# Performance work log

Hardware: AMD Instinct MI355X
Metric: run time of the kernel (lower is better)

Reference implementation:

```python
import jax, jax.numpy as jnp
from jax import lax

D_MODEL = 1024
BATCH = 16
SEQ = 256
DEPTH = 1
DEC_BATCH = 8
DEC_SEQ = 2048
PAST_LEN = 512

GRID_W = 64
EPS = 1e-6
MLA_HEADS = 8
MLA_NOPE = 64
MLA_ROPE = 32
MLA_V = 64
Q_LORA = 256
KV_LORA = 128
ROPE_BASE = 10000.0
ATTN_BLOCK = 128
RET_HEADS = 4
RET_DK = 128
RET_DV = 128
RET_CHUNK = 64
MIX_A = MLA_HEADS * MLA_V
MIX_B = RET_HEADS * RET_DV
IN_SIZES = (Q_LORA, KV_LORA, MLA_ROPE, RET_HEADS * RET_DK, RET_HEADS * RET_DK, MIX_B, MIX_B, D_MODEL, D_MODEL)
D_IN = Q_LORA + KV_LORA + MLA_ROPE + 2 * RET_HEADS * RET_DK + 2 * MIX_B + 2 * D_MODEL
PEER_HEADS = 8
PEER_DQ = 256
N_KEYS = 128
N_EXPERTS = N_KEYS * N_KEYS
PEER_TOPK = 16
PEER_BLOCK = 128


def _split(a, sizes):
    out = []
    start = 0
    for s in sizes:
        out.append(a[..., start:start + s])
        start += s
    return out


def _rmsnorm(x, g):
    xf = x.astype(jnp.float32)
    xf = xf * lax.rsqrt(jnp.mean(xf * xf, axis=-1, keepdims=True) + EPS)
    return xf.astype(x.dtype) * g


def _modulate(h, shift, scale):
    return h * (1 + scale) + shift


def _rope_2d(x):
    T = x.shape[1]
    rows = T // GRID_W
    row = jnp.repeat(jnp.arange(rows, dtype=jnp.float32), GRID_W)
    col = jnp.tile(jnp.arange(GRID_W, dtype=jnp.float32), rows)
    nf = MLA_ROPE // 4
    freqs = jnp.power(ROPE_BASE, -jnp.arange(nf, dtype=jnp.float32) / nf)
    ang = jnp.concatenate([row[:, None] * freqs, col[:, None] * freqs], axis=-1)
    ang = ang.reshape((T,) + (1,) * (x.ndim - 3) + (MLA_ROPE // 2,))
    cos = jnp.cos(ang).astype(x.dtype)
    sin = jnp.sin(ang).astype(x.dtype)
    x1, x2 = x[..., :MLA_ROPE // 2], x[..., MLA_ROPE // 2:]
    return jnp.concatenate([x1 * cos - x2 * sin, x1 * sin + x2 * cos], axis=-1)


def _project(h, w_in, q_norm, kv_norm, w_uq):
    B, T, _ = h.shape
    cq, ckv, kr, rq, rk, rv, rg, ga, gb = _split(h @ w_in, IN_SIZES)
    q = (_rmsnorm(cq, q_norm) @ w_uq).reshape(B, T, MLA_HEADS, MLA_NOPE + MLA_ROPE)
    qn, qr = q[..., :MLA_NOPE], q[..., MLA_NOPE:]
    ckv = _rmsnorm(ckv, kv_norm)
    rq = rq.reshape(B, T, RET_HEADS, RET_DK)
    rk = rk.reshape(B, T, RET_HEADS, RET_DK) * (RET_DK ** -0.5)
    rv = rv.reshape(B, T, RET_HEADS, RET_DV)
    return qn, qr, ckv, kr, rq, rk, rv, rg, ga, gb


def _expand_kv(ckv, w_ukv):
    B, T, _ = ckv.shape
    kv = (ckv @ w_ukv).reshape(B, T, MLA_HEADS, MLA_NOPE + MLA_V)
    return kv[..., :MLA_NOPE], kv[..., MLA_NOPE:]


def _mla_attend(q_nope, q_rope, k_nope, k_rope, v):
    B, Tq, H, _ = q_nope.shape
    nb = Tq // ATTN_BLOCK
    scale = (MLA_NOPE + MLA_ROPE) ** -0.5

    def block(qs):
        qn, qr = qs
        s = jnp.einsum('bqhd,bkhd->bhqk', qn, k_nope) + jnp.einsum('bqhr,bkr->bhqk', qr, k_rope)
        p = jax.nn.softmax(s.astype(jnp.float32) * scale, axis=-1).astype(v.dtype)
        return jnp.einsum('bhqk,bkhd->bqhd', p, v)

    qb = lambda a: jnp.moveaxis(a.reshape(B, nb, ATTN_BLOCK, H, a.shape[-1]), 1, 0)
    out = lax.map(block, (qb(q_nope), qb(q_rope)))
    return jnp.moveaxis(out, 0, 1).reshape(B, Tq, H * MLA_V)


def _retention_dir(q, k, v, decay_logit, s0):
    B, T, H, dk = q.shape
    dv = v.shape[-1]
    C = RET_CHUNK
    n = T // C
    lg = jax.nn.log_sigmoid(decay_logit.astype(jnp.float32))[:, None]
    idx = jnp.arange(C, dtype=jnp.float32)
    diff = idx[:, None] - idx[None, :]
    dmat = jnp.where(diff >= 0, jnp.exp(lg[:, :, None] * jnp.maximum(diff, 0.0)), 0.0)
    q_dec = jnp.exp(lg * (idx + 1.0)).T
    k_dec = jnp.exp(lg * (C - 1.0 - idx)).T
    c_dec = jnp.exp(lg[:, 0] * C)
    chunks = lambda a: jnp.moveaxis(a.astype(jnp.float32).reshape(B, n, C, H, a.shape[-1]), 1, 0)

    def step(S, inp):
        qc, kc, vc = inp
        sc = jnp.einsum('bihd,bjhd->bhij', qc, kc) * dmat
        intra = jnp.einsum('bhij,bjhe->bihe', sc, vc)
        cross = jnp.einsum('bihd,bhde->bihe', qc * q_dec[None, :, :, None], S)
        S_new = S * c_dec[None, :, None, None] + jnp.einsum('bjhd,bjhe->bhde', kc * k_dec[None, :, :, None], vc)
        return S_new, intra + cross

    S_fin, out = lax.scan(step, s0.astype(jnp.float32), (chunks(q), chunks(k), chunks(v)))
    out = jnp.moveaxis(out, 0, 1).reshape(B, T, H, dv)
    return out, S_fin.astype(s0.dtype)


def _retention(rq, rk, rv, rg, logit_f, logit_b, s0_f, s0_b, gn):
    y_f, s_f = _retention_dir(rq, rk, rv, logit_f, s0_f)
    y_b, s_b = _retention_dir(jnp.flip(rq, 1), jnp.flip(rk, 1), jnp.flip(rv, 1), logit_b, s0_b)
    y = y_f + jnp.flip(y_b, 1)
    mu = jnp.mean(y, axis=-1, keepdims=True)
    var = jnp.mean(jnp.square(y - mu), axis=-1, keepdims=True)
    y = ((y - mu) * lax.rsqrt(var + EPS)).astype(rv.dtype)
    B, T = y.shape[0], y.shape[1]
    y = y.reshape(B, T, MIX_B) * gn
    return jax.nn.silu(rg) * y, s_f, s_b


def _merge(attn, ret, ga, gb, w_up_a, w_up_b, w_o):
    return (jax.nn.sigmoid(ga) * (attn @ w_up_a) + jax.nn.sigmoid(gb) * (ret @ w_up_b)) @ w_o


def _peer(h, wq, keys1, keys2, u_tab, v_tab):
    B, T, D = h.shape
    xb_all = h.reshape(-1, PEER_BLOCK, D)

    def block(xb):
        q = (xb @ wq).reshape(PEER_BLOCK, PEER_HEADS, PEER_DQ)
        q1, q2 = q[..., :PEER_DQ // 2], q[..., PEER_DQ // 2:]
        s1 = jnp.einsum('nhd,hkd->nhk', q1, keys1).astype(jnp.float32)
        s2 = jnp.einsum('nhd,hkd->nhk', q2, keys2).astype(jnp.float32)
        v1, i1 = lax.top_k(s1, PEER_TOPK)
        v2, i2 = lax.top_k(s2, PEER_TOPK)
        cand = (v1[..., :, None] + v2[..., None, :]).reshape(PEER_BLOCK, PEER_HEADS, PEER_TOPK * PEER_TOPK)
        vals, ci = lax.top_k(cand, PEER_TOPK)
        e = jnp.take_along_axis(i1, ci // PEER_TOPK, axis=-1) * N_KEYS + jnp.take_along_axis(i2, ci % PEER_TOPK, axis=-1)
        g = jax.nn.softmax(vals, axis=-1).astype(xb.dtype)
        a = jax.nn.gelu(jnp.einsum('nd,nhkd->nhk', xb, u_tab[e]))
        return jnp.einsum('nhk,nhkd->nd', g * a, v_tab[e])

    return lax.map(block, xb_all).reshape(B, T, D)


def setup_inputs(seed: int = 0) -> dict:
    key = jax.random.key(seed)
    ks = iter(jax.random.split(key, 40))
    nrm = lambda shape, s: s * jax.random.normal(next(ks), shape, jnp.float32)
    ones = lambda shape: 1.0 + nrm(shape, 0.01)
    base_logit = jnp.log(jnp.exp2(5.0 + jnp.arange(RET_HEADS, dtype=jnp.float32)) - 1.0)
    return {
        'x_prompt': nrm((BATCH, SEQ, D_MODEL), 1.0),
        'x_sample': nrm((DEC_BATCH, DEC_SEQ, D_MODEL), 1.0),
        'c': nrm((DEC_BATCH, D_MODEL), 1.0),
        'cache_ckv': nrm((DEC_BATCH, DEPTH, PAST_LEN, KV_LORA), 1.0),
        'cache_krope': nrm((DEC_BATCH, DEPTH, PAST_LEN, MLA_ROPE), 1.0),
        'state_ret_fwd': nrm((DEC_BATCH, DEPTH, RET_HEADS, RET_DK, RET_DV), 0.5),
        'state_ret_bwd': nrm((DEC_BATCH, DEPTH, RET_HEADS, RET_DK, RET_DV), 0.5),
        'c_ctx': nrm((D_MODEL,), 1.0),
        'w_mod': nrm((DEPTH, D_MODEL, 6 * D_MODEL), 0.5 * D_MODEL ** -0.5),
        'b_mod': nrm((DEPTH, 6 * D_MODEL), 0.01),
        'norm_mix': ones((DEPTH, D_MODEL)),
        'norm_ffn': ones((DEPTH, D_MODEL)),
        'norm_final': ones((D_MODEL,)),
        'w_in': nrm((DEPTH, D_MODEL, D_IN), D_MODEL ** -0.5),
        'q_norm': ones((DEPTH, Q_LORA)),
        'kv_norm': ones((DEPTH, KV_LORA)),
        'w_uq': nrm((DEPTH, Q_LORA, MLA_HEADS * (MLA_NOPE + MLA_ROPE)), Q_LORA ** -0.5),
        'w_ukv': nrm((DEPTH, KV_LORA, MLA_HEADS * (MLA_NOPE + MLA_V)), KV_LORA ** -0.5),
        'ret_logit_fwd': base_logit[None, :] + nrm((DEPTH, RET_HEADS), 0.01),
        'ret_logit_bwd': base_logit[None, :] + nrm((DEPTH, RET_HEADS), 0.01),
        'ret_gn': ones((DEPTH, MIX_B)),
        'w_up_a': nrm((DEPTH, MIX_A, D_MODEL), MIX_A ** -0.5),
        'w_up_b': nrm((DEPTH, MIX_B, D_MODEL), MIX_B ** -0.5),
        'w_o': nrm((DEPTH, D_MODEL, D_MODEL), D_MODEL ** -0.5),
        'peer_wq': nrm((DEPTH, D_MODEL, PEER_HEADS * PEER_DQ), D_MODEL ** -0.5),
        'peer_keys1': nrm((DEPTH, PEER_HEADS, N_KEYS, PEER_DQ // 2), (PEER_DQ // 2) ** -0.5),
        'peer_keys2': nrm((DEPTH, PEER_HEADS, N_KEYS, PEER_DQ // 2), (PEER_DQ // 2) ** -0.5),
        'peer_u': nrm((DEPTH, N_EXPERTS, D_MODEL), D_MODEL ** -0.5),
        'peer_v': nrm((DEPTH, N_EXPERTS, D_MODEL), 0.1),
    }


def reference(x_prompt, x_sample, c, cache_ckv, cache_krope, state_ret_fwd, state_ret_bwd, c_ctx,
              w_mod, b_mod, norm_mix, norm_ffn, norm_final, w_in, q_norm, kv_norm, w_uq, w_ukv,
              ret_logit_fwd, ret_logit_bwd, ret_gn, w_up_a, w_up_b, w_o,
              peer_wq, peer_keys1, peer_keys2, peer_u, peer_v):
    xp, xs = x_prompt, x_sample
    new_ckv, new_kr, new_sf, new_sb = [], [], [], []
    for l in range(DEPTH):
        mod_c = jax.nn.silu(c_ctx) @ w_mod[l] + b_mod[l]
        mod_s = (jax.nn.silu(c) @ w_mod[l] + b_mod[l])[:, None, :]
        sh1c, sc1c, g1c, sh2c, sc2c, g2c = _split(mod_c, (D_MODEL,) * 6)
        sh1s, sc1s, g1s, sh2s, sc2s, g2s = _split(mod_s, (D_MODEL,) * 6)

        h = _modulate(_rmsnorm(xp, norm_mix[l]), sh1c, sc1c)
        qn, qr, ckv, kr, rq, rk, rv, rg, ga, gb = _project(h, w_in[l], q_norm[l], kv_norm[l], w_uq[l])
        kn, v = _expand_kv(ckv, w_ukv[l])
        attn = _mla_attend(qn, qr, kn, kr, v)
        zero = jnp.zeros((xp.shape[0], RET_HEADS, RET_DK, RET_DV), xp.dtype)
        ret, sf, sb = _retention(rq, rk, rv, rg, ret_logit_fwd[l], ret_logit_bwd[l], zero, zero, ret_gn[l])
        xp = xp + g1c * _merge(attn, ret, ga, gb, w_up_a[l], w_up_b[l], w_o[l])
        h = _modulate(_rmsnorm(xp, norm_ffn[l]), sh2c, sc2c)
        xp = xp + g2c * _peer(h, peer_wq[l], peer_keys1[l], peer_keys2[l], peer_u[l], peer_v[l])
        new_ckv.append(ckv)
        new_kr.append(kr)
        new_sf.append(sf)
        new_sb.append(sb)

        h = _modulate(_rmsnorm(xs, norm_mix[l]), sh1s, sc1s)
        qn, qr, ckv_s, kr_s, rq, rk, rv, rg, ga, gb = _project(h, w_in[l], q_norm[l], kv_norm[l], w_uq[l])
        qr = _rope_2d(qr)
        kr_s = _rope_2d(kr_s)
        ckv_all = jnp.concatenate([ckv_s, cache_ckv[:, l]], axis=1)
        kr_all = jnp.concatenate([kr_s, cache_krope[:, l]], axis=1)
        kn, v = _expand_kv(ckv_all, w_ukv[l])
        attn = _mla_attend(qn, qr, kn, kr_all, v)
        ret, _, _ = _retention(rq, rk, rv, rg, ret_logit_fwd[l], ret_logit_bwd[l],
# ... rest of the reference not shown
```

## Files before the change

kernel.hip:

```cpp
#include <hip/hip_runtime.h>
#include <hip/hip_cooperative_groups.h>
#include <cstdio>
namespace cg = cooperative_groups;

#define DI __device__ __forceinline__
typedef unsigned short bf16_t;
using bf16x8 = __attribute__((ext_vector_type(8))) short;
using f32x4 = __attribute__((ext_vector_type(4))) float;
using u32x4 = __attribute__((ext_vector_type(4))) unsigned;
using u32x2 = __attribute__((ext_vector_type(2))) unsigned;

#ifndef N_LAUNCH_SPLIT
#define N_LAUNCH_SPLIT 0
#endif

constexpr int NTOK = 20480, NPT = 4096, DM = 1024;
constexpr int NPHASE = 17;
constexpr size_t MiB = 1u << 20;
constexpr size_t OFF_WINT = 0, OFF_WUQT = 9 * MiB, OFF_WUKVT = 9 * MiB + 512 * 1024, OFF_WUPAT = 10 * MiB,
                 OFF_WUPBT = 11 * MiB, OFF_WOT = 12 * MiB, OFF_WCT = 14 * MiB, OFF_WPQB = 18 * MiB,
                 OFF_KEYSB = 22 * MiB, OFF_MOD = 22 * MiB + 512 * 1024, OFF_BAR = 22 * MiB + 768 * 1024, A0 = 24 * MiB;
constexpr size_t OFF_PD = A0 + 104 * MiB, OFF_H1 = A0 + 0, OFF_CQ = A0 + 40 * MiB, OFF_CKVRAW = A0 + 50 * MiB, OFF_KRRAW = A0 + 60 * MiB,
                 OFF_RQ = A0 + 63 * MiB, OFF_RK = A0 + 83 * MiB, OFF_KT = A0 + 103 * MiB, OFF_VT = A0 + 123 * MiB,
                 OFF_SRG = A0 + 143 * MiB, OFF_CKVALL = A0 + 163 * MiB, OFF_KRALL = A0 + 169 * MiB,
                 OFF_UF = A0 + 171 * MiB, OFF_UB = A0 + 187 * MiB,
                 OFF_SF = A0 + 0, OFF_SB = A0 + 8 * MiB, OFF_RET = A0 + 16 * MiB,
                 OFF_Q = A0 + 63 * MiB, OFF_KN = A0 + 93 * MiB, OFF_VTA = A0 + 117 * MiB, OFF_ATTN = A0 + 141 * MiB,
                 OFF_M = A0 + 163 * MiB,
                 OFF_H2 = A0 + 0, OFF_TABU = A0 + 40 * MiB, OFF_TABV = A0 + 56 * MiB, OFF_INVU = A0 + 72 * MiB,
                 OFF_INVV = A0 + 73 * MiB, OFF_ELIST = A0 + 74 * MiB, OFF_GLIST = A0 + 84 * MiB, OFF_SCORES = A0 + 104 * MiB;
constexpr size_t OUT_CKV = 20971520, OUT_KR = 21495808, OUT_SF = 21626880, OUT_SB = 22675456;
constexpr int NKV = 24576;
constexpr int SMEM_BYTES = 36864;

struct Params {
  const float *x_prompt, *x_sample, *c, *cache_ckv, *cache_krope, *st_f, *st_b, *c_ctx, *w_mod, *b_mod, *norm_mix,
      *norm_ffn, *norm_final, *w_in, *q_norm, *kv_norm, *w_uq, *w_ukv, *lg_f, *lg_b, *ret_gn, *w_up_a, *w_up_b, *w_o,
      *peer_wq, *keys1, *keys2, *peer_u, *peer_v;
  float* out;
  char* ws;
};

DI unsigned f2bf(float x) {
  unsigned u = __float_as_uint(x);
  u += 0x7fffu + ((u >> 16) & 1u);
  return u >> 16;
}
DI float bf2f(unsigned b) { return __uint_as_float(b << 16); }
typedef __bf16 hbf16x2_t __attribute__((ext_vector_type(2)));
typedef float hf32x2_t __attribute__((ext_vector_type(2)));
DI unsigned pack2(float a, float b) {
  hf32x2_t f = {a, b};
  return __builtin_bit_cast(unsigned, __builtin_convertvector(f, hbf16x2_t));
}
DI float ex2(float x) { return __builtin_amdgcn_exp2f(x); }
DI float bflo(unsigned u) { return __uint_as_float(u << 16); }
DI float bfhi(unsigned u) { return __uint_as_float(u & 0xffff0000u); }
DI float wsum(float v) {
#pragma unroll
  for (int o = 32; o > 0; o >>= 1) v += __shfl_xor(v, o);
  return v;
}
DI float sigmoidf_(float x) { return 1.f / (1.f + __expf(-x)); }
DI float siluf_(float x) { return x / (1.f + __expf(-x)); }
DI float geluf_(float x) { return 0.5f * x * (1.f + tanhf(0.7978845608028654f * (x + 0.044715f * x * x * x))); }
DI const float* xrow(const Params& p, int tok) {
  return tok < NPT ? p.x_prompt + (size_t)tok * DM : p.x_sample + (size_t)(tok - NPT) * DM;
}
DI int modidx(int tok) { return tok < NPT ? 0 : 1 + ((tok - NPT) >> 11); }
DI int kvrow(int tok) {
  if (tok < NPT) return tok;
  int t = tok - NPT;
  return NPT + (t >> 11) * 2560 + (t & 2047);
}
DI void st_bf16x16(bf16_t* dst, const float (&v)[16]) {
  u32x4 a, b;
  a[0] = pack2(v[0], v[1]); a[1] = pack2(v[2], v[3]); a[2] = pack2(v[4], v[5]); a[3] = pack2(v[6], v[7]);
  b[0] = pack2(v[8], v[9]); b[1] = pack2(v[10], v[11]); b[2] = pack2(v[12], v[13]); b[3] = pack2(v[14], v[15]);
  *(u32x4*)dst = a;
  *(u32x4*)(dst + 8) = b;
}
DI void st_f32x16(float* dst, const float (&v)[16]) {
#pragma unroll
  for (int i = 0; i < 4; ++i) *(float4*)(dst + 4 * i) = make_float4(v[4 * i], v[4 * i + 1], v[4 * i + 2], v[4 * i + 3]);
}
DI void ld_bf16x16(const bf16_t* src, float (&v)[16]) {
  u32x4 a = *(const u32x4*)src, b = *(const u32x4*)(src + 8);
#pragma unroll
  for (int i = 0; i < 4; ++i) {
    v[2 * i] = bflo(a[i]); v[2 * i + 1] = bfhi(a[i]);
    v[8 + 2 * i] = bflo(b[i]); v[8 + 2 * i + 1] = bfhi(b[i]);
  }
}

constexpr int LDK = 72;
template <int SCALE>
DI void gemm_kloop(f32x4 (&acc)[4][4], const bf16_t* __restrict__ A, int lda, const bf16_t* __restrict__ B, int ldb,
                   int K, char* smem, float sc_a, float sc_b) {
  bf16_t* As = (bf16_t*)smem;
  bf16_t* Bs = As + 128 * LDK;
  const int tid = threadIdx.x, lane = tid & 63, w = tid >> 6, wm = w >> 1, wn = w & 1, l15 = lane & 15, g = lane >> 4;
  u32x4 ra[4], rb[4];
  int arow[4], kc[4], ldsa[4], ldsb[4];
#pragma unroll
  for (int i = 0; i < 4; ++i) {
    int c = tid + 256 * i;
    int r = c >> 3;
    kc[i] = (c & 7) * 8;
    arow[i] = r;
    int rr = r & 63;
    int rho = (r & 64) | (((rr >> 2) & 3) << 4) | ((rr >> 4) << 2) | (rr & 3);
    ldsa[i] = rho * LDK + kc[i];
    ldsb[i] = r * LDK + kc[i];
  }
#pragma unroll
  for (int i = 0; i < 4; ++i) {
    ra[i] = *(const u32x4*)(A + (size_t)arow[i] * lda + kc[i]);
    rb[i] = *(const u32x4*)(B + (size_t)arow[i] * ldb + kc[i]);
  }
  for (int k0 = 0; k0 < K; k0 += 64) {
    __syncthreads();
#pragma unroll
    for (int i = 0; i < 4; ++i) {
      *(u32x4*)(As + ldsa[i]) = ra[i];
      *(u32x4*)(Bs + ldsb[i]) = rb[i];
    }
    __syncthreads();
    if (k0 + 64 < K) {
#pragma unroll
      for (int i = 0; i < 4; ++i) {
        ra[i] = *(const u32x4*)(A + (size_t)arow[i] * lda + k0 + 64 + kc[i]);
        rb[i] = *(const u32x4*)(B + (size_t)arow[i] * ldb + k0 + 64 + kc[i]);
      }
    }
#pragma unroll
    for (int ks = 0; ks < 2; ++ks) {
      bf16x8 af[4], bfr[4];
#pragma unroll
      for (int f = 0; f < 4; ++f)
        af[f] = *(const bf16x8*)(As + (wm * 64 + f * 16 + l15) * LDK + ks * 32 + g * 8);
#pragma unroll
      for (int c = 0; c < 4; ++c)
        bfr[c] = *(const bf16x8*)(Bs + (wn * 64 + c * 16 + l15) * LDK + ks * 32 + g * 8);
      if (SCALE) {
        float fac[8];
#pragma unroll
        for (int i = 0; i < 8; ++i) fac[i] = ex2(sc_a + sc_b * (float)(k0 + ks * 32 + g * 8 + i));
#pragma unroll
        for (int f = 0; f < 4; ++f) {
          u32x4 u = __builtin_bit_cast(u32x4, af[f]);
#pragma unroll
          for (int i = 0; i < 4; ++i) u[i] = pack2(bflo(u[i]) * fac[2 * i], bfhi(u[i]) * fac[2 * i + 1]);
          af[f] = __builtin_bit_cast(bf16x8, u);
        }
      }
#pragma unroll
      for (int f = 0; f < 4; ++f)
#pragma unroll
        for (int c = 0; c < 4; ++c) acc[f][c] = __builtin_amdgcn_mfma_f32_16x16x32_bf16(af[f], bfr[c], acc[f][c], 0, 0, 0);
    }
  }
}
DI void acc_zero(f32x4 (&acc)[4][4]) {
#pragma unroll
  for (int f = 0; f < 4; ++f)
#pragma unroll
    for (int c = 0; c < 4; ++c) acc[f][c] = f32x4{0.f, 0.f, 0.f, 0.f};
}
template <class F>
DI void epilogue(const f32x4 (&acc)[4][4], F&& epi) {
  const int tid = threadIdx.x, lane = tid & 63, w = tid >> 6, wm = w >> 1, wn = w & 1, l15 = lane & 15, g = lane >> 4;
#pragma unroll
  for (int c = 0; c < 4; ++c) {
    float v[16];
#pragma unroll
    for (int f = 0; f < 4; ++f)
#pragma unroll
      for (int j = 0; j < 4; ++j) v[f * 4 + j] = acc[f][c][j];
    epi(wm * 64 + 16 * g, wn * 64 + c * 16 + l15, v);
  }
}
DI bool tile_map(int it, int Ft, int Tt, int fsplit, int& ft, int& tt) {
  const int bid = blockIdx.x, nb = gridDim.x;
  int xcd = bid & 7, loc = bid >> 3, nloc = nb >> 3;
  if (loc >= nloc) return false;
  int fg = xcd % fsplit, tg = xcd / fsplit, tsplit = 8 / fsplit;
  int Fg = Ft / fsplit, Tg = Tt / tsplit;
  int i = loc + it * nloc;
  if (i >= Fg * Tg) return false;
  ft = fg * Fg + i % Fg;
  tt = tg * Tg + i / Fg;
  return true;
}
DI int vbid() {
  const int bid = blockIdx.x, nb = gridDim.x;
  if (nb & 7) return bid;
  return (bid & 7) * (nb >> 3) + (bid >> 3);
}

DI int colmap(int mode, int np) {
  if (mode == 1) return np < 416 ? np : (np < 512 ? -1 : np - 96);
  if (mode == 2) return np < 512 ? ((np >> 6) * 128 + (np & 63)) : (((np - 512) >> 6) * 128 + 64 + ((np - 512) & 63));
  return np;
}
DI void tconv_tile(const float* __restrict__ src, int ldsrc, bf16_t* __restrict__ dst, int K, int kt, int nt, int mode,
                   char* smem) {
  float* lds = (float*)smem;
  const int tid = threadIdx.x;
  {
    int col = tid & 63, rq = tid >> 6;
    int n = colmap(mode, nt * 64 + col);
#pragma unroll 4
    for (int r = 0; r < 16; ++r) {
      int kl = r * 4 + rq;
      float v = n >= 0 ? src[(size_t)(kt * 64 + kl) * ldsrc + n] : 0.f;
      lds[kl * 65 + col] = v;
    }
  }
  __syncthreads();
  {
    int nl = tid >> 2, kq = (tid & 3) * 16;
    float v[16];
#pragma unroll
    for (int i = 0; i < 16; ++i) v[i] = lds[(kq + i) * 65 + nl];
    st_bf16x16(dst + (size_t)(nt * 64 + nl) * K + kt * 64 + kq, v);
  }
  __syncthreads();
}
DI void mod_item(const Params& p, int item, char* smem) {
  float* sil = (float*)smem;
  const int tid = threadIdx.x;
  const int cg_ = item >> 2, slab = item & 3, kbase = slab * 256;
  for (int i = tid; i < 9 * 256; i += 256) {
    int j = i >> 8, k = kbase + (i & 255);
    float cv = j == 0 ? p.c_ctx[k] : p.c[(j - 1) * 1024 + k];
    sil[i] = siluf_(cv);
  }
  __syncthreads();
  const int kq = tid >> 6, nn = tid & 63, n0 = cg_ * 64;
  float acc[9];
#pragma unroll
  for (int j = 0; j < 9; ++j) acc[j] = 0.f;
#pragma unroll 1
  for (int i0 = 0; i0 < 64; i0 += 16) {
    float wv[16];
#pragma unroll
    for (int i = 0; i < 16; ++i) wv[i] = p.w_mod[(size_t)(kbase + kq + 4 * (i0 + i)) * 6144 + n0 + nn];
#pragma unroll
    for (int i = 0; i < 16; ++i)
#pragma unroll
      for (int j = 0; j < 9; ++j) acc[j] += sil[j * 256 + kq + 4 * (i0 + i)] * wv[i];
  }
  __syncthreads();
  float* part = (float*)smem + 9 * 256;
#pragma unroll
  for (int j = 0; j < 9; ++j) part[(kq * 9 + j) * 64 + nn] = acc[j];
  __syncthreads();
  float* mod = (float*)(p.ws + OFF_MOD);
  for (int i = tid; i < 9 * 64; i += 256) {
    int j = i >> 6, n = i & 63;
    float s = part[(0 * 9 + j) * 64 + n] + part[(1 * 9 + j) * 64 + n] + part[(2 * 9 + j) * 64 + n] + part[(3 * 9 + j) * 64 + n];
    if (slab == 0) s += p.b_mod[n0 + n];
    atomicAdd(mod + j * 6144 + n0 + n, s);
  }
  __syncthreads();
}
DI void conv_flat(const float* __restrict__ src, bf16_t* __restrict__ dst, size_t n) {
  size_t i = ((size_t)blockIdx.x * 256 + threadIdx.x) * 8;
  const size_t stride = (size_t)gridDim.x * 256 * 8;
  for (; i < n; i += stride) {
    float4 a = *(const float4*)(src + i), b = *(const float4*)(src + i + 4);
    u32x4 o;
    o[0] = pack2(a.x, a.y); o[1] = pack2(a.z, a.w); o[2] = pack2(b.x, b.y); o[3] = pack2(b.z, b.w);
    *(u32x4*)(dst + i) = o;
  }
}
DI void phase0(const Params& p, char* smem) {
  const int bid = blockIdx.x, nb = gridDim.x;
  char* ws = p.ws;
  const int n_mod = 384;
  const int t_in = 16 * 72, t_uq = 4 * 12, t_ukv = 2 * 16, t_upa = 8 * 16, t_upb = 8 * 16, t_o = 16 * 16;
  const int total = n_mod + t_in + t_uq + t_ukv + t_upa + t_upb + t_o;
  for (int it = bid; it < total; it += nb) {
    int i = it;
    if (i < n_mod) { mod_item(p, i, smem); continue; }
    i -= n_mod;
    if (i < t_in) { tconv_tile(p.w_in, 4512, (bf16_t*)(ws + OFF_WINT), 1024, i / 72, i % 72, 1, smem); continue; }
    i -= t_in;
    if (i < t_uq) { tconv_tile(p.w_uq, 768, (bf16_t*)(ws + OFF_WUQT), 256, i / 12, i % 12, 0, smem); continue; }
    i -= t_uq;
    if (i < t_ukv) { tconv_tile(p.w_ukv, 1024, (bf16_t*)(ws + OFF_WUKVT), 128, i / 16, i % 16, 2, smem); continue; }
    i -= t_ukv;
    if (i < t_upa) { tconv_tile(p.w_up_a, 1024, (bf16_t*)(ws + OFF_WUPAT), 512, i / 16, i % 16, 0, smem); continue; }
    i -= t_upa;
    if (i < t_upb) { tconv_tile(p.w_up_b, 1024, (bf16_t*)(ws + OFF_WUPBT), 512, i / 16, i % 16, 0, smem); continue; }
    i -= t_upb;
    tconv_tile(p.w_o, 1024, (bf16_t*)(ws + OFF_WOT), 1024, i / 16, i % 16, 0, smem);
  }
  conv_flat(p.peer_wq, (bf16_t*)(ws + OFF_WPQB), (size_t)1024 * 2048);
  {
    size_t i = ((size_t)bid * 256 + threadIdx.x) * 8;
    const size_t stride = (size_t)nb * 256 * 8;
    bf16_t* kb = (bf16_t*)(ws + OFF_KEYSB);
    for (; i < (size_t)2 * 131072; i += stride) {
      int half = i >= 131072;
      size_t s = i - (size_t)half * 131072;
      int h = (int)(s >> 14);
      size_t r = s & 16383;
      const float* src = (half ? p.keys2 : p.keys1) + s;
      float4 a = *(const float4*)(src), b = *(const float4*)(src + 4);
      u32x4 o;
      o[0] = pack2(a.x, a.y); o[1] = pack2(a.z, a.w); o[2] = pack2(b.x, b.y); o[3] = pack2(b.z, b.w);
// ... 283 lines not shown
        *(u32x4*)(Vs + e * 72 + c2) = *(const u32x4*)(vT + (size_t)(h * 128 + e) * NTOK + key0 + c2);
      }
      __syncthreads();
      bf16x8 P[NQT][2];
#pragma unroll
      for (int qt = 0; qt < NQT; ++qt) {
        f32x4 s[4];
#pragma unroll
        for (int kk = 0; kk < 4; ++kk) s[kk] = f32x4{0.f, 0.f, 0.f, 0.f};
#pragma unroll
        for (int ks = 0; ks < 4; ++ks) {
#pragma unroll
          for (int kk = 0; kk < 4; ++kk) {
            bf16x8 a = *(const bf16x8*)(Ks + (kk * 16 + l15) * 136 + ks * 32 + g * 8);
            s[kk] = __builtin_amdgcn_mfma_f32_16x16x32_bf16(a, Q[qt][ks], s[kk], 0, 0, 0);
          }
        }
        const int iq = (tokw + qt * 16 + l15) & 255;
#pragma unroll
        for (int kk = 0; kk < 4; ++kk) {
#pragma unroll
          for (int j = 0; j < 4; ++j) {
            int jk = kt * 64 + kk * 16 + 4 * g + j;
            int diff = iq - jk;
            float dm = diff > 0 ? ex2(l2f * (float)diff) : (diff < 0 ? ex2(l2b * (float)(-diff)) : 2.f);
            s[kk][j] *= dm;
          }
        }
#pragma unroll
        for (int k2 = 0; k2 < 2; ++k2) {
          u32x4 u;
          u[0] = pack2(s[2 * k2][0], s[2 * k2][1]);
          u[1] = pack2(s[2 * k2][2], s[2 * k2][3]);
          u[2] = pack2(s[2 * k2 + 1][0], s[2 * k2 + 1][1]);
          u[3] = pack2(s[2 * k2 + 1][2], s[2 * k2 + 1][3]);
          P[qt][k2] = __builtin_bit_cast(bf16x8, u);
        }
      }
#pragma unroll
      for (int k2 = 0; k2 < 2; ++k2) {
#pragma unroll
        for (int et = 0; et < 8; ++et) {
          u32x2 lo = *(const u32x2*)(Vs + (et * 16 + l15) * 72 + k2 * 32 + 4 * g);
          u32x2 hi = *(const u32x2*)(Vs + (et * 16 + l15) * 72 + k2 * 32 + 16 + 4 * g);
          u32x4 u;
          u[0] = lo[0]; u[1] = lo[1]; u[2] = hi[0]; u[3] = hi[1];
          bf16x8 a = __builtin_bit_cast(bf16x8, u);
#pragma unroll
          for (int qt = 0; qt < NQT; ++qt) o[et][qt] = __builtin_amdgcn_mfma_f32_16x16x32_bf16(a, P[qt][k2], o[et][qt], 0, 0, 0);
        }
      }
    }
    if (blk >= 16) {
#pragma unroll 1
      for (int dir = 0; dir < 2; ++dir) {
        const bf16_t* S = (dir ? Sb : Sf) + (size_t)((blk - 16) * 4 + h) * 16384;
        float dq[NQT];
#pragma unroll
        for (int qt = 0; qt < NQT; ++qt) {
          int iq = (tokw + qt * 16 + l15) & 255;
          dq[qt] = dir ? exp2f(l2b * (float)(256 - iq)) : exp2f(l2f * (float)(iq + 1));
        }
#pragma unroll
        for (int ks = 0; ks < 4; ++ks) {
          bf16x8 qs[NQT];
#pragma unroll
          for (int qt = 0; qt < NQT; ++qt) qs[qt] = scale_frag(Q[qt][ks], dq[qt]);
#pragma unroll
          for (int et = 0; et < 8; ++et) {
            bf16x8 a = *(const bf16x8*)(S + (size_t)(et * 16 + l15) * 128 + ks * 32 + g * 8);
#pragma unroll
            for (int qt = 0; qt < NQT; ++qt) o[et][qt] = __builtin_amdgcn_mfma_f32_16x16x32_bf16(a, qs[qt], o[et][qt], 0, 0, 0);
          }
        }
      }
    }
#pragma unroll
    for (int qt = 0; qt < NQT; ++qt) {
      const int tok = tokw + qt * 16 + l15;
      float s1 = 0.f;
#pragma unroll
      for (int et = 0; et < 8; ++et)
#pragma unroll
        for (int j = 0; j < 4; ++j) s1 += o[et][qt][j];
      s1 += __shfl_xor(s1, 16);
      s1 += __shfl_xor(s1, 32);
      const float mu = s1 * (1.f / 128.f);
      float s2 = 0.f;
#pragma unroll
      for (int et = 0; et < 8; ++et)
#pragma unroll
        for (int j = 0; j < 4; ++j) {
          float dlt = o[et][qt][j] - mu;
          s2 += dlt * dlt;
        }
      s2 += __shfl_xor(s2, 16);
      s2 += __shfl_xor(s2, 32);
      const float rstd = rsqrtf(s2 * (1.f / 128.f) + 1e-6f);
#pragma unroll
      for (int et = 0; et < 8; ++et) {
        const int e = h * 128 + et * 16 + 4 * g;
        float4 gn = *(const float4*)(p.ret_gn + e);
        u32x2 sg = *(const u32x2*)(srg + (size_t)tok * 512 + e);
        u32x2 ov;
        ov[0] = pack2((o[et][qt][0] - mu) * rstd * gn.x * bflo(sg[0]), (o[et][qt][1] - mu) * rstd * gn.y * bfhi(sg[0]));
        ov[1] = pack2((o[et][qt][2] - mu) * rstd * gn.z * bflo(sg[1]), (o[et][qt][3] - mu) * rstd * gn.w * bfhi(sg[1]));
        *(u32x2*)(ret + (size_t)tok * 512 + e) = ov;
      }
    }
  }
}

DI void phase6(const Params& p, char* smem) {
  char* ws = p.ws;
  const bf16_t* cqn = (const bf16_t*)(ws + OFF_CQ);
  const bf16_t* wuqT = (const bf16_t*)(ws + OFF_WUQT);
  bf16_t* q = (bf16_t*)(ws + OFF_Q);
  for (int it = 0;; ++it) {
    int ft, tt;
    if (!tile_map(it, 6, 160, 1, ft, tt)) break;
    f32x4 acc[4][4];
    acc_zero(acc);
    gemm_kloop<0>(acc, wuqT + (size_t)ft * 128 * 256, 256, cqn + (size_t)tt * 128 * 256, 256, 256, smem, 0.f, 0.f);
    epilogue(acc, [&](int m, int n, float (&v)[16]) { st_bf16x16(q + (size_t)(tt * 128 + n) * 768 + ft * 128 + m, v); });
  }
  const bf16_t* ckvall = (const bf16_t*)(ws + OFF_CKVALL);
  const bf16_t* wukvT = (const bf16_t*)(ws + OFF_WUKVT);
  bf16_t* Kn = (bf16_t*)(ws + OFF_KN);
  bf16_t* Vt = (bf16_t*)(ws + OFF_VTA);
  for (int it = 0;; ++it) {
    int ft, tt;
    if (!tile_map(it, 8, 192, 1, ft, tt)) break;
    f32x4 acc[4][4];
    acc_zero(acc);
    const bf16_t* W = wukvT + (size_t)ft * 128 * 128;
    const bf16_t* X = ckvall + (size_t)tt * 128 * 128;
    if (ft < 4) {
      gemm_kloop<0>(acc, W, 128, X, 128, 128, smem, 0.f, 0.f);
      epilogue(acc, [&](int m, int n, float (&v)[16]) { st_bf16x16(Kn + (size_t)(tt * 128 + n) * 512 + ft * 128 + m, v); });
    } else {
      gemm_kloop<0>(acc, X, 128, W, 128, 128, smem, 0.f, 0.f);
      epilogue(acc, [&](int m, int n, float (&v)[16]) { st_bf16x16(Vt + (size_t)((ft - 4) * 128 + n) * NKV + tt * 128 + m, v); });
    }
  }
}

DI void phase7(const Params& p, char* smem) {
  char* ws = p.ws;
  const bf16_t* q = (const bf16_t*)(ws + OFF_Q);
  const bf16_t* Kn = (const bf16_t*)(ws + OFF_KN);
  const bf16_t* Vt = (const bf16_t*)(ws + OFF_VTA);
  const bf16_t* krall = (const bf16_t*)(ws + OFF_KRALL);
  bf16_t* attn = (bf16_t*)(ws + OFF_ATTN);
  bf16_t* Ks = (bf16_t*)smem;
  bf16_t* Vs = Ks + 64 * 104;
  const int tid = threadIdx.x, lane = tid & 63, w = tid >> 6, l15 = lane & 15, g = lane >> 4;
  const float qscale = 0.10206207261596577f * 1.4426950408889634f;
  for (int item = vbid(); item < 1280; item += gridDim.x) {
    int b, h, qtok0, keyrow0, nkt;
    bool sample;
    if (item < 1024) {
      sample = true; b = item >> 7; h = (item >> 4) & 7; int qb = item & 15;
      qtok0 = NPT + b * 2048 + qb * 128; keyrow0 = NPT + b * 2560; nkt = 40;
    } else {
      int it2 = item - 1024;
      sample = false; b = it2 >> 4; h = (it2 >> 1) & 7; int qb = it2 & 1;
      qtok0 = b * 256 + qb * 128; keyrow0 = b * 256; nkt = 4;
    }
    bf16x8 Q[2][3];
#pragma unroll
    for (int qt = 0; qt < 2; ++qt) {
      const int tokq = qtok0 + w * 32 + qt * 16 + l15;
      const bf16_t* qp = q + (size_t)tokq * 768 + h * 96;
#pragma unroll
      for (int ks = 0; ks < 3; ++ks) {
        u32x4 u = *(const u32x4*)(qp + ks * 32 + g * 8);
        float v[8];
#pragma unroll
        for (int i = 0; i < 4; ++i) { v[2 * i] = bflo(u[i]); v[2 * i + 1] = bfhi(u[i]); }
        if (ks == 2 && sample) {
          u32x4 up = *(const u32x4*)(qp + 64 + (g ^ 2) * 8);
          float pv[8];
#pragma unroll
          for (int i = 0; i < 4; ++i) { pv[2 * i] = bflo(up[i]); pv[2 * i + 1] = bfhi(up[i]); }
          int t = (tokq - NPT) & 2047;
          float pos = (g & 1) ? (float)(t & 63) : (float)(t >> 6);
#pragma unroll
          for (int i = 0; i < 8; ++i) {
            float fr = exp2f(-(float)i * 1.6609640474436813f);
            float sn, cs;
            sincosf(pos * fr, &sn, &cs);
            v[i] = g < 2 ? v[i] * cs - pv[i] * sn : pv[i] * sn + v[i] * cs;
          }
        }
        u32x4 o4;
#pragma unroll
        for (int i = 0; i < 4; ++i) o4[i] = pack2(v[2 * i] * qscale, v[2 * i + 1] * qscale);
        Q[qt][ks] = __builtin_bit_cast(bf16x8, o4);
      }
    }
    f32x4 o[4][2];
#pragma unroll
    for (int et = 0; et < 4; ++et)
#pragma unroll
      for (int qt = 0; qt < 2; ++qt) o[et][qt] = f32x4{0.f, 0.f, 0.f, 0.f};
    float mrun[2] = {-1e30f, -1e30f}, lrun[2] = {0.f, 0.f};
    u32x4 rk_[3], rv_[2];
    auto gload = [&](int kt) {
      const int row0 = keyrow0 + kt * 64;
#pragma unroll
      for (int i = 0; i < 3; ++i) {
        int c = tid + 256 * i;
        int r = c / 12, cc = c - r * 12;
        rk_[i] = cc < 8 ? *(const u32x4*)(Kn + (size_t)(row0 + r) * 512 + h * 64 + cc * 8)
                        : *(const u32x4*)(krall + (size_t)(row0 + r) * 32 + (cc - 8) * 8);
      }
#pragma unroll
      for (int i = 0; i < 2; ++i) {
        int c = tid + 256 * i;
        int e = c >> 3, cc = (c & 7) * 8;
        rv_[i] = *(const u32x4*)(Vt + (size_t)(h * 64 + e) * NKV + row0 + cc);
      }
    };
    gload(0);
#pragma unroll 1
    for (int kt = 0; kt < nkt; ++kt) {
      __syncthreads();
#pragma unroll
      for (int i = 0; i < 3; ++i) {
        int c = tid + 256 * i;
        int r = c / 12, cc = c - r * 12;
        *(u32x4*)(Ks + r * 104 + cc * 8) = rk_[i];
      }
#pragma unroll
      for (int i = 0; i < 2; ++i) {
        int c = tid + 256 * i;
        int e = c >> 3, cc = (c & 7) * 8;
        *(u32x4*)(Vs + e * 72 + cc) = rv_[i];
      }
      __syncthreads();
      if (kt + 1 < nkt) gload(kt + 1);
      f32x4 s[4][2];
#pragma unroll
      for (int kk = 0; kk < 4; ++kk)
#pragma unroll
        for (int qt = 0; qt < 2; ++qt) s[kk][qt] = f32x4{0.f, 0.f, 0.f, 0.f};
#pragma unroll
      for (int ks = 0; ks < 3; ++ks) {
#pragma unroll
        for (int kk = 0; kk < 4; ++kk) {
          bf16x8 a = *(const bf16x8*)(Ks + (kk * 16 + l15) * 104 + ks * 32 + g * 8);
#pragma unroll
          for (int qt = 0; qt < 2; ++qt) s[kk][qt] = __builtin_amdgcn_mfma_f32_16x16x32_bf16(a, Q[qt][ks], s[kk][qt], 0, 0, 0);
        }
      }
      bf16x8 P[2][2];
#pragma unroll
      for (int qt = 0; qt < 2; ++qt) {
        float mx = s[0][qt][0];
#pragma unroll
        for (int kk = 0; kk < 4; ++kk)
#pragma unroll
          for (int j = 0; j < 4; ++j) mx = fmaxf(mx, s[kk][qt][j]);
        mx = fmaxf(mx, __shfl_xor(mx, 16));
        mx = fmaxf(mx, __shfl_xor(mx, 32));
        const float mnew = fmaxf(mrun[qt], mx);
        const float alpha = ex2(mrun[qt] - mnew);
        mrun[qt] = mnew;
        float ps = 0.f;
#pragma unroll
        for (int kk = 0; kk < 4; ++kk)
#pragma unroll
          for (int j = 0; j < 4; ++j) {
            float e_ = ex2(s[kk][qt][j] - mnew);
            s[kk][qt][j] = e_;
            ps += e_;
          }
        lrun[qt] = lrun[qt] * alpha + ps;
#pragma unroll
        for (int et = 0; et < 4; ++et)
#pragma unroll
          for (int j = 0; j < 4; ++j) o[et][qt][j] *= alpha;
#pragma unroll
        for (int k2 = 0; k2 < 2; ++k2) {
          u32x4 u;
          u[0] = pack2(s[2 * k2][qt][0], s[2 * k2][qt][1]);
          u[1] = pack2(s[2 * k2][qt][2], s[2 * k2][qt][3]);
          u[2] = pack2(s[2 * k2 + 1][qt][0], s[2 * k2 + 1][qt][1]);
          u[3] = pack2(s[2 * k2 + 1][qt][2], s[2 * k2 + 1][qt][3]);
          P[qt][k2] = __builtin_bit_cast(bf16x8, u);
        }
      }
#pragma unroll
      for (int k2 = 0; k2 < 2; ++k2) {
#pragma unroll
        for (int et = 0; et < 4; ++et) {
          u32x2 lo = *(const u32x2*)(Vs + (et * 16 + l15) * 72 + k2 * 32 + 4 * g);
          u32x2 hi = *(const u32x2*)(Vs + (et * 16 + l15) * 72 + k2 * 32 + 16 + 4 * g);
          u32x4 u;
          u[0] = lo[0]; u[1] = lo[1]; u[2] = hi[0]; u[3] = hi[1];
          bf16x8 a = __builtin_bit_cast(bf16x8, u);
#pragma unroll
          for (int qt = 0; qt < 2; ++qt) o[et][qt] = __builtin_amdgcn_mfma_f32_16x16x32_bf16(a, P[qt][k2], o[et][qt], 0, 0, 0);
        }
      }
    }
#pragma unroll
    for (int qt = 0; qt < 2; ++qt) {
      const int tokq = qtok0 + w * 32 + qt * 16 + l15;
      float lt = lrun[qt];
      lt += __shfl_xor(lt, 16);
      lt += __shfl_xor(lt, 32);
      const float inv = 1.f / lt;
#pragma unroll
      for (int et = 0; et < 4; ++et) {
        u32x2 ov;
        ov[0] = pack2(o[et][qt][0] * inv, o[et][qt][1] * inv);
        ov[1] = pack2(o[et][qt][2] * inv, o[et][qt][3] * inv);
        *(u32x2*)(attn + (size_t)tokq * 512 + h * 64 + et * 16 + 4 * g) = ov;
      }
    }
  }
}

DI void phase8(const Params& p, char* smem) {
  char* ws = p.ws;
  const bf16_t* attn = (const bf16_t*)(ws + OFF_ATTN);
  const bf16_t* ret = (const bf16_t*)(ws + OFF_RET);
  const bf16_t* wa = (const bf16_t*)(ws + OFF_WUPAT);
  const bf16_t* wb = (const bf16_t*)(ws + OFF_WUPBT);
  const bf16_t* sga = (const bf16_t*)p.out;
  const bf16_t* sgb = sga + (size_t)NTOK * 1024;
  bf16_t* mbuf = (bf16_t*)(ws + OFF_M);
  const int tid = threadIdx.x, lane = tid & 63, w = tid >> 6, wm = w >> 1, wn = w & 1, l15 = lane & 15, g = lane >> 4;
  for (int it = 0;; ++it) {
    int ft, tt;
    if (!tile_map(it, 8, 160, 1, ft, tt)) break;
    f32x4 acc[4][4];
    acc_zero(acc);
    gemm_kloop<0>(acc, wa + (size_t)ft * 128 * 512, 512, attn + (size_t)tt * 128 * 512, 512, 512, smem, 0.f, 0.f);
#pragma unroll
    for (int c = 0; c < 4; ++c) {
      const size_t off = (size_t)(tt * 128 + wn * 64 + c * 16 + l15) * 1024 + ft * 128 + wm * 64 + 16 * g;
      float a[16], bq[16];
      ld_bf16x16(sga + off, a);
      ld_bf16x16(sgb + off, bq);
#pragma unroll
      for (int f = 0; f < 4; ++f)
#pragma unroll
        for (int j = 0; j < 4; ++j) acc[f][c][j] *= a[f * 4 + j] / fmaxf(bq[f * 4 + j], 1e-30f);
    }
    gemm_kloop<0>(acc, wb + (size_t)ft * 128 * 512, 512, ret + (size_t)tt * 128 * 512, 512, 512, smem, 0.f, 0.f);
    epilogue(acc, [&](int m, int n, float (&v)[16]) {
      const size_t off = (size_t)(tt * 128 + n) * 1024 + ft * 128 + m;
      float bq[16];
      ld_bf16x16(sgb + off, bq);
#pragma unroll
      for (int i = 0; i < 16; ++i) v[i] *= bq[i];
      st_bf16x16(mbuf + off, v);
    });
  }
}
DI void phase9(const Params& p, char* smem) {
  char* ws = p.ws;
  const bf16_t* mbuf = (const bf16_t*)(ws + OFF_M);
  const bf16_t* wo = (const bf16_t*)(ws + OFF_WOT);
  const float* mod = (const float*)(ws + OFF_MOD);
  for (int it = 0;; ++it) {
    int ft, tt;
    if (!tile_map(it, 8, 160, 1, ft, tt)) break;
    f32x4 acc[4][4];
    acc_zero(acc);
    gemm_kloop<0>(acc, wo + (size_t)ft * 128 * 1024, 1024, mbuf + (size_t)tt * 128 * 1024, 1024, 1024, smem, 0.f, 0.f);
    epilogue(acc, [&](int m, int n, float (&v)[16]) {
      const int tok = tt * 128 + n, feat = ft * 128 + m;
      const float* xr = xrow(p, tok) + feat;
      const float* g1 = mod + modidx(tok) * 6144 + 2048 + feat;
#pragma unroll
      for (int i = 0; i < 4; ++i) {
        float4 xv = *(const float4*)(xr + 4 * i), gv = *(const float4*)(g1 + 4 * i);
        v[4 * i] = xv.x + gv.x * v[4 * i];
        v[4 * i + 1] = xv.y + gv.y * v[4 * i + 1];
        v[4 * i + 2] = xv.z + gv.z * v[4 * i + 2];
        v[4 * i + 3] = xv.w + gv.w * v[4 * i + 3];
      }
      st_f32x16(p.out + (size_t)tok * DM + feat, v);
    });
  }
}
DI void conv_fp8_rows(const float* __restrict__ src, unsigned char* __restrict__ dst, float* __restrict__ inv) {
  const int lane = threadIdx.x & 63, w = threadIdx.x >> 6;
  for (int r = blockIdx.x * 4 + w; r < 16384; r += gridDim.x * 4) {
    const float* sp = src + (size_t)r * 1024 + lane * 16;
    float4 v[4];
    float am = 0.f;
#pragma unroll
    for (int i = 0; i < 4; ++i) {
      v[i] = *(const float4*)(sp + 4 * i);
      am = fmaxf(am, fmaxf(fmaxf(fabsf(v[i].x), fabsf(v[i].y)), fmaxf(fabsf(v[i].z), fabsf(v[i].w))));
    }
#pragma unroll
    for (int o = 32; o > 0; o >>= 1) am = fmaxf(am, __shfl_xor(am, o));
    const float sc = am > 0.f ? 448.f / am : 1.f;
    u32x4 o4;
#pragma unroll
    for (int i = 0; i < 4; ++i) {
      int wd = 0;
      wd = __builtin_amdgcn_cvt_pk_fp8_f32(v[i].x * sc, v[i].y * sc, wd, false);
      wd = __builtin_amdgcn_cvt_pk_fp8_f32(v[i].z * sc, v[i].w * sc, wd, true);
      o4[i] = (unsigned)wd;
    }
    *(u32x4*)(dst + ((size_t)(lane >> 3) * 16384 + r) * 128 + (lane & 7) * 16) = o4;
    if (lane == 0) inv[r] = am > 0.f ? am * (1.f / 448.f) : 1.f;
  }
}
DI void phase10(const Params& p, char* smem) {
  rows_norm_mod(p, p.norm_ffn, 3072, 4096, true, (bf16_t*)(p.ws + OFF_H2));
  conv_fp8_rows(p.peer_u, (unsigned char*)(p.ws + OFF_TABU), (float*)(p.ws + OFF_INVU));
  conv_fp8_rows(p.peer_v, (unsigned char*)(p.ws + OFF_TABV), (float*)(p.ws + OFF_INVV));
}
DI void phase11(const Params& p, char* smem) {
  char* ws = p.ws;
  const bf16_t* h2 = (const bf16_t*)(ws + OFF_H2);
  const bf16_t* wct = (const bf16_t*)(ws + OFF_WCT);
  bf16_t* sc = (bf16_t*)(ws + OFF_SCORES);
  for (int it = 0;; ++it) {
    int ft, tt;
    if (!tile_map(it, 16, 160, 2, ft, tt)) break;
    f32x4 acc[4][4];
    acc_zero(acc);
    gemm_kloop<0>(acc, wct + (size_t)ft * 128 * 1024, 1024, h2 + (size_t)tt * 128 * 1024, 1024, 1024, smem, 0.f, 0.f);
    epilogue(acc, [&](int m, int n, float (&v)[16]) { st_bf16x16(sc + (size_t)(tt * 128 + n) * 2048 + ft * 128 + m, v); });
  }
}

DI unsigned okey(float f) {
  unsigned u = __float_as_uint(f);
  return (u & 0x80000000u) ? ~u : (u | 0x80000000u);
}
DI void wave_lds_sync() {
  __builtin_amdgcn_fence(__ATOMIC_ACQ_REL, "workgroup");
  __builtin_amdgcn_wave_barrier();
}
DI unsigned okey16(unsigned b) { return (b & 0x8000u) ? (~b & 0xFFFFu) : (b | 0x8000u); }
DI unsigned inv_okey16(unsigned k) { return (k & 0x8000u) ? (k & 0x7FFFu) : (~k & 0xFFFFu); }
DI unsigned inv_okey(unsigned k) { return (k & 0x80000000u) ? (k & 0x7FFFFFFFu) : ~k; }
DI void ins16(unsigned (&L)[16], unsigned x) {
#pragma unroll
  for (int i = 0; i < 16; ++i) {
    unsigned t = max(L[i], x);
    x = min(L[i], x);
    L[i] = t;
  }
}
DI unsigned sel16(const unsigned (&A)[16], int i) {
  unsigned r = 0u;
#pragma unroll
// ... 410 lines not shown
```

Before: 1.762 ms.

## Double-buffer LDS tiles in GEMM k-loop and MLA attention key loop

The shared GEMM k-loop and the attention key-tile loop now ping-pong between two LDS buffers. The next tile is stored into the idle buffer after compute, and the global load for the tile after that is issued at the same time, so each iteration needs one barrier instead of two. The cost is doubled LDS per block (SMEM_BYTES raised to 73728), which can reduce occupancy in a persistent cooperative kernel. It also keeps two tiles' worth of global loads in flight per thread.

```diff
diff --git a/kernel.hip b/kernel.hip
--- a/kernel.hip
+++ b/kernel.hip
@@ -31,7 +31,7 @@
                  OFF_INVV = A0 + 73 * MiB, OFF_ELIST = A0 + 74 * MiB, OFF_GLIST = A0 + 84 * MiB, OFF_SCORES = A0 + 104 * MiB;
 constexpr size_t OUT_CKV = 20971520, OUT_KR = 21495808, OUT_SF = 21626880, OUT_SB = 22675456;
 constexpr int NKV = 24576;
-constexpr int SMEM_BYTES = 36864;
+constexpr int SMEM_BYTES = 73728;
 
 struct Params {
   const float *x_prompt, *x_sample, *c, *cache_ckv, *cache_krope, *st_f, *st_b, *c_ctx, *w_mod, *b_mod, *norm_mix,
@@ -118,30 +118,33 @@
     ra[i] = *(const u32x4*)(A + (size_t)arow[i] * lda + kc[i]);
     rb[i] = *(const u32x4*)(B + (size_t)arow[i] * ldb + kc[i]);
   }
-  for (int k0 = 0; k0 < K; k0 += 64) {
-    __syncthreads();
+  __syncthreads();
+#pragma unroll
+  for (int i = 0; i < 4; ++i) {
+    *(u32x4*)(As + ldsa[i]) = ra[i];
+    *(u32x4*)(Bs + ldsb[i]) = rb[i];
+  }
+  if (64 < K) {
 #pragma unroll
     for (int i = 0; i < 4; ++i) {
-      *(u32x4*)(As + ldsa[i]) = ra[i];
-      *(u32x4*)(Bs + ldsb[i]) = rb[i];
-    }
-    __syncthreads();
-    if (k0 + 64 < K) {
-#pragma unroll
-      for (int i = 0; i < 4; ++i) {
-        ra[i] = *(const u32x4*)(A + (size_t)arow[i] * lda + k0 + 64 + kc[i]);
-        rb[i] = *(const u32x4*)(B + (size_t)arow[i] * ldb + k0 + 64 + kc[i]);
-      }
-    }
+      ra[i] = *(const u32x4*)(A + (size_t)arow[i] * lda + 64 + kc[i]);
+      rb[i] = *(const u32x4*)(B + (size_t)arow[i] * ldb + 64 + kc[i]);
+    }
+  }
+  __syncthreads();
+  int buf = 0;
+  for (int k0 = 0; k0 < K; k0 += 64, buf ^= 1) {
+    const bf16_t* Ac = As + buf * (256 * LDK);
+    const bf16_t* Bc = Bs + buf * (256 * LDK);
 #pragma unroll
     for (int ks = 0; ks < 2; ++ks) {
       bf16x8 af[4], bfr[4];
 #pragma unroll
       for (int f = 0; f < 4; ++f)
-        af[f] = *(const bf16x8*)(As + (wm * 64 + f * 16 + l15) * LDK + ks * 32 + g * 8);
+        af[f] = *(const bf16x8*)(Ac + (wm * 64 + f * 16 + l15) * LDK + ks * 32 + g * 8);
 #pragma unroll
       for (int c = 0; c < 4; ++c)
-        bfr[c] = *(const bf16x8*)(Bs + (wn * 64 + c * 16 + l15) * LDK + ks * 32 + g * 8);
+        bfr[c] = *(const bf16x8*)(Bc + (wn * 64 + c * 16 + l15) * LDK + ks * 32 + g * 8);
       if (SCALE) {
         float fac[8];
 #pragma unroll
@@ -158,6 +161,23 @@
       for (int f = 0; f < 4; ++f)
 #pragma unroll
         for (int c = 0; c < 4; ++c) acc[f][c] = __builtin_amdgcn_mfma_f32_16x16x32_bf16(af[f], bfr[c], acc[f][c], 0, 0, 0);
+    }
+    if (k0 + 64 < K) {
+      bf16_t* An = As + (buf ^ 1) * (256 * LDK);
+      bf16_t* Bn = Bs + (buf ^ 1) * (256 * LDK);
+#pragma unroll
+      for (int i = 0; i < 4; ++i) {
+        *(u32x4*)(An + ldsa[i]) = ra[i];
+        *(u32x4*)(Bn + ldsb[i]) = rb[i];
+      }
+      if (k0 + 128 < K) {
+#pragma unroll
+        for (int i = 0; i < 4; ++i) {
+          ra[i] = *(const u32x4*)(A + (size_t)arow[i] * lda + k0 + 128 + kc[i]);
+          rb[i] = *(const u32x4*)(B + (size_t)arow[i] * ldb + k0 + 128 + kc[i]);
+        }
+      }
+      __syncthreads();
     }
   }
 }
@@ -747,8 +767,7 @@
   const bf16_t* Vt = (const bf16_t*)(ws + OFF_VTA);
   const bf16_t* krall = (const bf16_t*)(ws + OFF_KRALL);
   bf16_t* attn = (bf16_t*)(ws + OFF_ATTN);
-  bf16_t* Ks = (bf16_t*)smem;
-  bf16_t* Vs = Ks + 64 * 104;
+  bf16_t* Ks0 = (bf16_t*)smem;
   const int tid = threadIdx.x, lane = tid & 63, w = tid >> 6, l15 = lane & 15, g = lane >> 4;
   const float qscale = 0.10206207261596577f * 1.4426950408889634f;
   for (int item = vbid(); item < 1280; item += gridDim.x) {
@@ -817,24 +836,31 @@
         rv_[i] = *(const u32x4*)(Vt + (size_t)(h * 64 + e) * NKV + row0 + cc);
       }
     };
-    gload(0);
-#pragma unroll 1
-    for (int kt = 0; kt < nkt; ++kt) {
-      __syncthreads();
+    auto lstore = [&](int b) {
+      bf16_t* Kd = Ks0 + b * 11264;
+      bf16_t* Vd = Kd + 64 * 104;
 #pragma unroll
       for (int i = 0; i < 3; ++i) {
         int c = tid + 256 * i;
         int r = c / 12, cc = c - r * 12;
-        *(u32x4*)(Ks + r * 104 + cc * 8) = rk_[i];
+        *(u32x4*)(Kd + r * 104 + cc * 8) = rk_[i];
       }
 #pragma unroll
       for (int i = 0; i < 2; ++i) {
         int c = tid + 256 * i;
         int e = c >> 3, cc = (c & 7) * 8;
-        *(u32x4*)(Vs + e * 72 + cc) = rv_[i];
-      }
-      __syncthreads();
-      if (kt + 1 < nkt) gload(kt + 1);
+        *(u32x4*)(Vd + e * 72 + cc) = rv_[i];
+      }
+    };
+    gload(0);
+    __syncthreads();
+    lstore(0);
+    if (nkt > 1) gload(1);
+    __syncthreads();
+#pragma unroll 1
+    for (int kt = 0; kt < nkt; ++kt) {
+      const bf16_t* Ks = Ks0 + (kt & 1) * 11264;
+      const bf16_t* Vs = Ks + 64 * 104;
       f32x4 s[4][2];
 #pragma unroll
       for (int kk = 0; kk < 4; ++kk)
@@ -898,6 +924,11 @@
 #pragma unroll
           for (int qt = 0; qt < 2; ++qt) o[et][qt] = __builtin_amdgcn_mfma_f32_16x16x32_bf16(a, P[qt][k2], o[et][qt], 0, 0, 0);
         }
+      }
+      if (kt + 1 < nkt) {
+        lstore((kt + 1) & 1);
+        if (kt + 2 < nkt) gload(kt + 2);
+        __syncthreads();
       }
     }
 #pragma unroll
```

Result: no change. 1.735 ms (-1.5%).
